# Kernel optimization log

Measured on AMD Instinct MI355X. Metric: run time of the kernel, lower is better.

Reference implementation:

```python
"""Hybrid decoder layer: macaron SwiGLU FFNs around a parallel-branch token mixer.

Per layer (pre-RMSNorm, plain residual adds):
  x = x + 0.5 * SwiGLU_1(RMSNorm(x))
  h = RMSNorm(x)
  p = h @ W_in   (single combined projection; columns partitioned into
                  [short-conv b,c,u | rwkv7 r,k,v,decay-lora-down,iclr-lora-down,gate-lora-down | branch gates gA,gB])
  branch A (gated short conv): yA = W_outA( b * causal_dwconv3( c * u ) )
  branch B (RWKV-7 time mix) : token shift, data-dependent decay, vector-valued
                               delta-rule state S_t = S diag(w) + (S(-kk)) (kk*a)^T + v k^T
                               yB = W_outB( (GroupNorm(S r) + bonus) * g )
  x = x + W_o( sigmoid(gA) * yA + sigmoid(gB) * yB )
  x = x + 0.5 * SwiGLU_2(RMSNorm(x))
Final RMSNorm.
Input x: (BATCH, SEQ, D_MODEL) float32. Output: (BATCH, SEQ, D_MODEL).
"""
import jax, jax.numpy as jnp
from jax import lax

D_MODEL = 1024
BATCH = 2
SEQ = 8192
DEPTH = 1

D_CONV = D_MODEL // 2
CONV_W = 3
D_RWKV = D_MODEL // 2
HEAD_SIZE = 64
N_HEADS = D_RWKV // HEAD_SIZE
DECAY_LORA = 64
ICLR_LORA = 64
GATE_LORA = 128
GN_EPS = 64e-5
D_FF = 2816
RMS_EPS = 1e-6

COLS_A = 3 * D_CONV
COLS_B = 3 * D_RWKV + DECAY_LORA + ICLR_LORA + GATE_LORA
COLS_G = 2 * D_MODEL
COLS_IN = COLS_A + COLS_B + COLS_G
SPLIT_B = [D_RWKV, 2 * D_RWKV, 3 * D_RWKV, 3 * D_RWKV + DECAY_LORA, 3 * D_RWKV + DECAY_LORA + ICLR_LORA]


def rms_norm(x, g):
    xf = x.astype(jnp.float32)
    y = xf * lax.rsqrt(jnp.mean(xf * xf, axis=-1, keepdims=True) + RMS_EPS)
    return (y * g.astype(jnp.float32)).astype(x.dtype)


def swiglu(x, w_gate, w_up, w_down):
    return (jax.nn.silu(x @ w_gate) * (x @ w_up)) @ w_down


def token_shift(p):
    return jnp.pad(p, ((0, 0), (1, 0), (0, 0)))[:, :-1]


def causal_dwconv(u, w):
    return lax.conv_general_dilated(
        u, w[:, None, :].astype(u.dtype), window_strides=(1,),
        padding=[(CONV_W - 1, 0)], dimension_numbers=("NWC", "WIO", "NWC"),
        feature_group_count=u.shape[-1])


def wkv7_scan(r, w, k, v, a, b):
    bsz, _, h, n = r.shape

    def step(S, inp):
        r_t, w_t, k_t, v_t, a_t, b_t = inp
        sa = jnp.einsum("bhvk,bhk->bhv", S, a_t)
        S = S * w_t[:, :, None, :] + sa[..., None] * b_t[:, :, None, :] + v_t[..., None] * k_t[:, :, None, :]
        y = jnp.einsum("bhvk,bhk->bhv", S, r_t)
        return S, y

    xs = tuple(jnp.moveaxis(t, 1, 0) for t in (r, w, k, v, a, b))
    S0 = jnp.zeros((bsz, h, n, n), jnp.float32)
    _, ys = lax.scan(step, S0, xs)
    return jnp.moveaxis(ys, 0, 1)


def setup_inputs(seed: int = 0) -> dict:
    key = jax.random.key(seed)
    ks = iter(jax.random.split(key, 40))
    f32 = jnp.float32

    def nrm(shape, scale):
        return jax.random.normal(next(ks), shape, f32) * scale

    def gain(shape):
        return 1.0 + 0.01 * jax.random.normal(next(ks), shape, f32)

    L = DEPTH
    return {
        "x": jax.random.normal(next(ks), (BATCH, SEQ, D_MODEL), f32),
        "ffn1_norm": gain((L, D_MODEL)),
        "ffn1_w_gate": nrm((L, D_MODEL, D_FF), D_MODEL ** -0.5),
        "ffn1_w_up": nrm((L, D_MODEL, D_FF), D_MODEL ** -0.5),
        "ffn1_w_down": nrm((L, D_FF, D_MODEL), D_FF ** -0.5),
        "mix_norm": gain((L, D_MODEL)),
        "w_in": nrm((L, D_MODEL, COLS_IN), D_MODEL ** -0.5),
        "conv_w": nrm((L, CONV_W, D_CONV), CONV_W ** -0.5),
        "w_out_a": nrm((L, D_CONV, D_MODEL), D_CONV ** -0.5),
        "mu_b": jax.random.uniform(next(ks), (L, COLS_B), f32),
        "w0": nrm((L, D_RWKV), 0.5) - 0.5,
        "w_decay_up": nrm((L, DECAY_LORA, D_RWKV), 0.5 * DECAY_LORA ** -0.5),
        "a0": nrm((L, D_RWKV), 0.1),
        "w_iclr_up": nrm((L, ICLR_LORA, D_RWKV), ICLR_LORA ** -0.5),
        "w_gate_up": nrm((L, GATE_LORA, D_RWKV), GATE_LORA ** -0.5),
        "k_k": 0.85 + nrm((L, D_RWKV), 0.05),
        "k_a": 1.0 + nrm((L, D_RWKV), 0.05),
        "r_k": nrm((L, N_HEADS, HEAD_SIZE), 0.1),
        "ln_x_w": gain((L, D_RWKV)),
        "ln_x_b": nrm((L, D_RWKV), 0.01),
        "w_out_b": nrm((L, D_RWKV, D_MODEL), D_RWKV ** -0.5),
        "w_o": nrm((L, D_MODEL, D_MODEL), D_MODEL ** -0.5),
        "ffn2_norm": gain((L, D_MODEL)),
        "ffn2_w_gate": nrm((L, D_MODEL, D_FF), D_MODEL ** -0.5),
        "ffn2_w_up": nrm((L, D_MODEL, D_FF), D_MODEL ** -0.5),
        "ffn2_w_down": nrm((L, D_FF, D_MODEL), D_FF ** -0.5),
        "final_norm": gain((D_MODEL,)),
    }


def token_mixer(h, w_in, conv_w, w_out_a, mu_b, w0, w_decay_up, a0, w_iclr_up,
                w_gate_up, k_k, k_a, r_k, ln_x_w, ln_x_b, w_out_b, w_o):
    bsz, t, _ = h.shape
    f32 = jnp.float32
    p = h @ w_in
    pa, pb, pg = jnp.split(p, [COLS_A, COLS_A + COLS_B], axis=-1)

    b_gate, c_gate, u = jnp.split(pa, 3, axis=-1)
    y_a = (b_gate * causal_dwconv(c_gate * u, conv_w)) @ w_out_a

    pb = pb + (token_shift(pb) - pb) * mu_b
    r, k, v, xw, xa, xg = jnp.split(pb, SPLIT_B, axis=-1)
    w_log = -jax.nn.softplus(-(w0 + jnp.tanh(xw) @ w_decay_up)) - 0.5
    decay = jnp.exp(-jnp.exp(w_log.astype(f32)))
    iclr = jax.nn.sigmoid(a0 + xa @ w_iclr_up)
    g = jax.nn.sigmoid(xg) @ w_gate_up

    def heads(z):
        return z.astype(f32).reshape(bsz, t, N_HEADS, HEAD_SIZE)

    kk = heads(k * k_k)
    kk = kk / jnp.maximum(jnp.sqrt(jnp.sum(kk * kk, axis=-1, keepdims=True)), 1e-12)
    k = k * (1.0 + (iclr - 1.0) * k_a)
    rh, kh, vh, ah = heads(r), heads(k), heads(v), heads(iclr)
    y = wkv7_scan(rh, heads(decay), kh, vh, -kk, kk * ah)

    mu = jnp.mean(y, axis=-1, keepdims=True)
    var = jnp.mean(jnp.square(y - mu), axis=-1, keepdims=True)
    y = (y - mu) * lax.rsqrt(var + GN_EPS)
    y = (y * ln_x_w.astype(f32).reshape(N_HEADS, HEAD_SIZE)
         + ln_x_b.astype(f32).reshape(N_HEADS, HEAD_SIZE))
    y = y + jnp.sum(rh * kh * r_k.astype(f32), axis=-1, keepdims=True) * vh
    y = y.reshape(bsz, t, D_RWKV).astype(h.dtype)
    y_b = (y * g) @ w_out_b

    g_a, g_b = jnp.split(pg, 2, axis=-1)
    merged = jax.nn.sigmoid(g_a) * y_a + jax.nn.sigmoid(g_b) * y_b
    return merged @ w_o


def reference(x, ffn1_norm, ffn1_w_gate, ffn1_w_up, ffn1_w_down, mix_norm, w_in,
              conv_w, w_out_a, mu_b, w0, w_decay_up, a0, w_iclr_up, w_gate_up,
              k_k, k_a, r_k, ln_x_w, ln_x_b, w_out_b, w_o, ffn2_norm,
              ffn2_w_gate, ffn2_w_up, ffn2_w_down, final_norm):
    for l in range(DEPTH):
        x = x + 0.5 * swiglu(rms_norm(x, ffn1_norm[l]), ffn1_w_gate[l], ffn1_w_up[l], ffn1_w_down[l])
        x = x + token_mixer(rms_norm(x, mix_norm[l]), w_in[l], conv_w[l], w_out_a[l], mu_b[l],
                            w0[l], w_decay_up[l], a0[l], w_iclr_up[l], w_gate_up[l],
                            k_k[l], k_a[l], r_k[l], ln_x_w[l], ln_x_b[l], w_out_b[l], w_o[l])
        x = x + 0.5 * swiglu(rms_norm(x, ffn2_norm[l]), ffn2_w_gate[l], ffn2_w_up[l], ffn2_w_down[l])
    return rms_norm(x, final_norm)
```

## Files before the change

kernel.hip:

```cpp
#include <hip/hip_runtime.h>
#include <hip/hip_cooperative_groups.h>
#include <cstdio>
#include <cstdint>
namespace cg = cooperative_groups;

#ifndef MK_PER_PHASE
#define MK_PER_PHASE 0
#endif
#ifndef PROBE_REPMASK
#define PROBE_REPMASK 0
#endif
#define PROBE_SYNCREP 1
#define PROBE_PBDRY 0
constexpr int NWAVES = 8;
constexpr int T = 8192, D = 1024, M = 16384, FF = 2816, NPH = 16;
constexpr size_t MiB = 1u << 20;
constexpr size_t WS_W1GU = 1 * MiB, WS_W1D = 12 * MiB, WS_W2GU = 17 * MiB + MiB / 2, WS_W2D = 28 * MiB + MiB / 2, WS_WIN = 34 * MiB, WS_WOA = 44 * MiB + MiB / 2,
                 WS_WOB = 45 * MiB + MiB / 2, WS_WO = 46 * MiB + MiB / 2, WS_WL = 48 * MiB + MiB / 2;
constexpr size_t WS_XB = 50 * MiB, WS_SSQ0 = 82 * MiB, WS_SSQ1 = 83 * MiB, WS_SSQ2 = 84 * MiB, WS_R = 85 * MiB;
constexpr size_t WS_HID = WS_R, WS_PA = WS_R, WS_PB = WS_R + 48 * MiB, WS_ZA = WS_R + 104 * MiB, WS_LIN = WS_R + 120 * MiB, WS_NS = WS_R + 128 * MiB, WS_ZB = WS_R + 144 * MiB;
constexpr size_t WS_LOGW = WS_R, WS_ICLR = WS_R + 16 * MiB, WS_GG = WS_R + 32 * MiB;
constexpr size_t WS_PC = WS_W1GU;
constexpr size_t WS_SG = WS_R, WS_MRG = WS_R + 64 * MiB;
constexpr size_t WS_END = WS_R + 160 * MiB;
// ... 268 lines not shown
        if constexpr (ALIGN_EPI) { if (wr == 1) PG8_BAR; }
    }
    PG8_WAIT_V(0);
    if constexpr (!ALIGN_EPI) { if (wr == 0) PG8_BAR; }
    PG8_BAR;
    if constexpr (Epi::AFTER_DRAIN) { E.fused(acc, cur, wr, wc, fr, fq, lds, wid, lane); S.done(cur); }
#undef PG8_SA
#undef PG8_SB
#undef PG8_STAGE
#undef PG8_LDA
#undef PG8_LDB
#undef PG8_MMA
#undef PG8_WAIT_V
#undef PG8_WAIT_L
#undef PG8_BAR
#undef PG8_SCHED
}
}
struct Args { const float* in[27]; float* out; unsigned char* ws; int ph_lo, ph_hi; };

__device__ __forceinline__ void transpose_item(const float* W, int K, int N, bf16* WT, const float* gain, int il, LAS float* scr, int item, int lane) {
    const int nblk = N / 32, kb = item / nblk, nb = item % nblk, k0 = 64 * kb, n0 = 32 * nb;
#pragma unroll 8
    for (int i = 0; i < 32; ++i) { const int kk = 2 * i + (lane >> 5); float v = W[(size_t)(k0 + kk) * N + n0 + (lane & 31)]; if (gain) v *= gain[k0 + kk]; scr[kk * 33 + (lane & 31)] = v; }
    LDS_WAIT(); asm volatile("" ::: "memory");
    const int drow0 = il ? (((n0 >> 7) << 8) + (n0 & 127) + (il == 2 ? 128 : 0)) : n0;
    const int c = lane & 7;
#pragma unroll
    for (int j = 0; j < 4; ++j) { const int n = (lane >> 3) + 8 * j; const LAS float* s = scr + (8 * c) * 33 + n;
        v4u o; o.x = pk2(s[0 * 33], s[1 * 33]); o.y = pk2(s[2 * 33], s[3 * 33]); o.z = pk2(s[4 * 33], s[5 * 33]); o.w = pk2(s[6 * 33], s[7 * 33]);
        *(v4u*)(WT + (size_t)(drow0 + n) * K + k0 + 8 * c) = o; }
    LDS_WAIT(); asm volatile("" ::: "memory");
}
__device__ __forceinline__ void phase_prologue(tab_t tab, LAS unsigned char* lds, int tid, int lane, int wave) {
    asm volatile("" : "+v"(lane), "+v"(tid));
    unsigned char* ws = WSP();
    LAS float* scr = (LAS float*)(lds + wave * 16384);
    const int G = gridDim.x, gw = blockIdx.x * NWAVES + wave, NGW = G * NWAVES;
    constexpr int I_GU = (D / 64) * (FF / 32), I_DN = (FF / 64) * (D / 32), I_IN = (D / 64) * (5376 / 32), I_OA = (512 / 64) * (D / 32), I_O = (D / 64) * (D / 32);
    constexpr int NITEMS = 4 * I_GU + 2 * I_DN + I_IN + 2 * I_OA + I_O;
    for (int it = gw; it < NITEMS; it += NGW) {
        int r = it;
        if (r < I_GU) { transpose_item(INP(2), D, FF, (bf16*)(ws + WS_W1GU), INP(1), 1, scr, r, lane); continue; } r -= I_GU;
        if (r < I_GU) { transpose_item(INP(3), D, FF, (bf16*)(ws + WS_W1GU), INP(1), 2, scr, r, lane); continue; } r -= I_GU;
        if (r < I_DN) { transpose_item(INP(4), FF, D, (bf16*)(ws + WS_W1D), nullptr, 0, scr, r, lane); continue; } r -= I_DN;
        if (r < I_GU) { transpose_item(INP(23), D, FF, (bf16*)(ws + WS_W2GU), INP(22), 1, scr, r, lane); continue; } r -= I_GU;
        if (r < I_GU) { transpose_item(INP(24), D, FF, (bf16*)(ws + WS_W2GU), INP(22), 2, scr, r, lane); continue; } r -= I_GU;
        if (r < I_DN) { transpose_item(INP(25), FF, D, (bf16*)(ws + WS_W2D), nullptr, 0, scr, r, lane); continue; } r -= I_DN;
        if (r < I_IN) { transpose_item(INP(6), D, 5376, (bf16*)(ws + WS_WIN), INP(5), 0, scr, r, lane); continue; } r -= I_IN;
        if (r < I_OA) { transpose_item(INP(8), 512, D, (bf16*)(ws + WS_WOA), nullptr, 0, scr, r, lane); continue; } r -= I_OA;
        if (r < I_OA) { transpose_item(INP(20), 512, D, (bf16*)(ws + WS_WOB), nullptr, 0, scr, r, lane); continue; } r -= I_OA;
        transpose_item(INP(21), D, D, (bf16*)(ws + WS_WO), nullptr, 0, scr, r, lane);
    }
    { bf16* WL = (bf16*)(ws + WS_WL); const float* wdu = INP(11); const float* wiu = INP(13); const float* wgu = INP(14);
      for (int idx = blockIdx.x * 512 + tid; idx < 1536 * 256; idx += G * 512) {
          const int n = idx >> 8, kc = idx & 255; float v = 0.f;
          if (n < 512) { if (kc < 64) v = wdu[kc * 512 + n]; }
          else if (n < 1024) { if (kc >= 64 && kc < 128) v = wiu[(kc - 64) * 512 + (n - 512)]; }
          else { if (kc >= 128) v = wgu[(kc - 128) * 512 + (n - 1024)]; }
          WL[idx] = (bf16)f2bf(v); } }
    { const float* x = INP(0); bf16* xb = (bf16*)(ws + WS_XB); float* ssq0 = (float*)(ws + WS_SSQ0);
      for (int m = gw; m < M; m += NGW) {
          const f32x4* xr = (const f32x4*)(x + (size_t)m * D) + lane; f32x4 v[4]; float s = 0.f;
#pragma unroll
          for (int j = 0; j < 4; ++j) { v[j] = xr[64 * j]; s += (v[j][0] * v[j][0] + v[j][1] * v[j][1]) + (v[j][2] * v[j][2] + v[j][3] * v[j][3]); }
          s = wave_sum(s);
          unsigned long long* o8 = (unsigned long long*)(xb + (size_t)m * D) + lane;
#pragma unroll
          for (int j = 0; j < 4; ++j) o8[64 * j] = (unsigned long long)pk2(v[j][0], v[j][1]) | ((unsigned long long)pk2(v[j][2], v[j][3]) << 32);
          if (lane < 16) ssq0[(size_t)m * 16 + lane] = (lane == 0) ? s : 0.f;
      } }
}

__device__ __forceinline__ void ld8(const bf16* p, float (&v)[8]) {
    const v4u w = *(const v4u*)p;
    v[0] = __uint_as_float(w.x << 16); v[1] = __uint_as_float(w.x & 0xffff0000u); v[2] = __uint_as_float(w.y << 16); v[3] = __uint_as_float(w.y & 0xffff0000u);
    v[4] = __uint_as_float(w.z << 16); v[5] = __uint_as_float(w.z & 0xffff0000u); v[6] = __uint_as_float(w.w << 16); v[7] = __uint_as_float(w.w & 0xffff0000u);
}
__device__ __forceinline__ void st8(bf16* p, const float (&v)[8]) {
    v4u w; w.x = pk2(v[0], v[1]); w.y = pk2(v[2], v[3]); w.z = pk2(v[4], v[5]); w.w = pk2(v[6], v[7]); *(v4u*)p = w;
}
__device__ __forceinline__ void phase_prep(tab_t tab, int tid) {
    asm volatile("" : "+v"(tid));
    unsigned char* ws = WSP();
    const bf16* PA = (const bf16*)(ws + WS_PA); const bf16* PB = (const bf16*)(ws + WS_PB);
// ... 18 lines not shown
#pragma unroll
        for (int j = 0; j < 8; ++j) acc[j] *= bb[j];
        st8(ZA + (size_t)m * 512 + c0, acc);
    }
    for (int it = gt; it < M * 32; it += NT) {
        const int m = it >> 5, c0 = (it & 31) * 8, t = m & (T - 1);
        float x[8], xp[8];
        const bf16* row = PB + (size_t)m * 1792 + 1536 + c0;
        ld8(row, x);
        if (t >= 1) ld8(row - 1792, xp); else {
#pragma unroll
            for (int j = 0; j < 8; ++j) xp[j] = 0.f; }
#pragma unroll
        for (int j = 0; j < 8; ++j) { float v = x[j] + (xp[j] - x[j]) * mu[1536 + c0 + j]; x[j] = (c0 < 64) ? tanhf_(v) : ((c0 < 128) ? v : sigmf(v)); }
        st8(LIN + (size_t)m * 256 + c0, x);
    }
}

struct ScanCtx {
    const bf16* PB; const bf16* LOGW; const bf16* ICLR; const bf16* GG; bf16* ZB; float* PC; float* NS;
    const float* mu; const float* k_k; const float* k_a; const float* r_k; const float* lnw; const float* lnb;
};
template <int CTRL> __device__ __forceinline__ float dppx(float x) {
    const int xi = __builtin_bit_cast(int, x);
    return __builtin_bit_cast(float, __builtin_amdgcn_update_dpp(xi, xi, CTRL, 0xF, 0xF, false));
}
__device__ __forceinline__ float wave_sum_dpp(float v) {
    v += dppx<0xB1>(v); v += dppx<0x4E>(v); v += dppx<0x141>(v); v += dppx<0x140>(v);
    const int vi = __builtin_bit_cast(int, v);
    const float s0 = __builtin_bit_cast(float, __builtin_amdgcn_readlane(vi, 0)), s1 = __builtin_bit_cast(float, __builtin_amdgcn_readlane(vi, 16));
    const float s2 = __builtin_bit_cast(float, __builtin_amdgcn_readlane(vi, 32)), s3 = __builtin_bit_cast(float, __builtin_amdgcn_readlane(vi, 48));
    return (s0 + s1) + (s2 + s3);
}
struct Raw8 { unsigned r[8], k[8], v[8], lw[8], ic[8]; };
__device__ __forceinline__ void load_raw(const ScanCtx& X, int mb, int hc, Raw8& q) {
#pragma unroll
    for (int s = 0; s < 8; ++s) {
        const bf16* row = X.PB + (size_t)(mb + s) * 1792;
        q.r[s] = row[hc]; q.k[s] = row[512 + hc]; q.v[s] = row[1024 + hc];
        q.lw[s] = X.LOGW[(size_t)(mb + s) * 512 + hc]; q.ic[s] = X.ICLR[(size_t)(mb + s) * 512 + hc];
    }
}
template <int MODE>
__device__ __forceinline__ void scan_task(const ScanCtx& X, int cid, LAS float* wl, int lane) {
    asm volatile("" : "+v"(lane));
    const int bh = cid >> 6, c = cid & 63, b = bh >> 3, h = bh & 7;
    const int m0 = b * T + c * 128;
    const int rg = lane >> 2, ks = lane & 3;
    const int hc = h * 64 + lane;
    float S[4][16];
#pragma unroll
    for (int i = 0; i < 4; ++i)
#pragma unroll
        for (int e = 0; e < 16; ++e) S[i][e] = (MODE == 0 && (rg * 4 + i) == (ks * 16 + e)) ? 1.f : 0.f;
    if (MODE == 2 && c > 0) {
        const float* src = X.NS + (size_t)(cid - 1) * 4096;
#pragma unroll
        for (int i = 0; i < 4; ++i)
#pragma unroll
            for (int q = 0; q < 4; ++q) { const f32x4 v = *(const f32x4*)(src + (rg * 4 + i) * 64 + ks * 16 + q * 4); S[i][4 * q] = v[0]; S[i][4 * q + 1] = v[1]; S[i][4 * q + 2] = v[2]; S[i][4 * q + 3] = v[3]; }
    }
    const float mu_r = X.mu[hc], mu_k = X.mu[512 + hc], mu_v = X.mu[1024 + hc];
    const float kk_c = X.k_k[hc], ka_c = X.k_a[hc], rk_c = X.r_k[hc], lnw = X.lnw[hc], lnb = X.lnb[hc];
    LAS float* LA = wl; LAS float* LW = wl + 512; LAS float* LB = wl + 1024; LAS float* LK = wl + 1536; LAS float* LR = wl + 2048; LAS float* LV = wl + 2560; LAS float* LY = wl + 3072; LAS float* LBon = wl + 3584;
    float rp = 0.f, kp = 0.f, vp = 0.f;
    if (c > 0) { const bf16* row = X.PB + (size_t)(m0 - 1) * 1792; rp = bf2f(row[hc]); kp = bf2f(row[512 + hc]); vp = bf2f(row[1024 + hc]); }
    Raw8 cur; load_raw(X, m0, hc, cur);
    for (int sub = 0; sub < 16; ++sub) {
        const int mb = m0 + sub * 8;
#pragma unroll
        for (int s = 0; s < 8; ++s) {
            const float rc = __uint_as_float(cur.r[s] << 16), kc = __uint_as_float(cur.k[s] << 16), vc = __uint_as_float(cur.v[s] << 16);
            const float r = rc + (rp - rc) * mu_r, k = kc + (kp - kc) * mu_k, v = vc + (vp - vc) * mu_v;
            rp = rc; kp = kc; vp = vc;
            const float lw = __uint_as_float(cur.lw[s] << 16), ic = __uint_as_float(cur.ic[s] << 16);
            float kk = k * kk_c; const float n2 = wave_sum_dpp(kk * kk); kk = kk * rsqrtf(fmaxf(n2, 1e-24f));
            const float k2 = k * (1.0f + (ic - 1.0f) * ka_c);
            LA[s * 64 + lane] = -kk; LW[s * 64 + lane] = __expf(lw); LB[s * 64 + lane] = kk * ic;
            if (MODE >= 1) { LK[s * 64 + lane] = k2; LV[s * 64 + lane] = v; }
            if (MODE == 2) { LR[s * 64 + lane] = r; const float bon = wave_sum_dpp(r * k2 * rk_c); if (lane == 0) LBon[s] = bon; }
        }
        if (sub < 15) load_raw(X, mb + 8, hc, cur);
        unsigned gq[8];
        if (MODE == 2) {
#pragma unroll
            for (int s = 0; s < 8; ++s) gq[s] = X.GG[(size_t)(mb + s) * 512 + hc];
        }
        asm volatile("s_waitcnt lgkmcnt(0)" ::: "memory"); __builtin_amdgcn_wave_barrier();
#pragma nounroll
        for (int s = 0; s < 8; ++s) {
            f32x4 a4[4], w4[4], b4[4], k4[4], r4[4]; f32x4 vv = (f32x4){0.f, 0.f, 0.f, 0.f};
#pragma unroll
            for (int q = 0; q < 4; ++q) { a4[q] = *(const LAS f32x4*)(LA + s * 64 + ks * 16 + 4 * q); w4[q] = *(const LAS f32x4*)(LW + s * 64 + ks * 16 + 4 * q); b4[q] = *(const LAS f32x4*)(LB + s * 64 + ks * 16 + 4 * q); }
            if (MODE >= 1) {
#pragma unroll
                for (int q = 0; q < 4; ++q) k4[q] = *(const LAS f32x4*)(LK + s * 64 + ks * 16 + 4 * q);
                vv = *(const LAS f32x4*)(LV + s * 64 + rg * 4);
            }
            if (MODE == 2) {
#pragma unroll
                for (int q = 0; q < 4; ++q) r4[q] = *(const LAS f32x4*)(LR + s * 64 + ks * 16 + 4 * q);
            }
            float sa[4];
#pragma unroll
            for (int i = 0; i < 4; ++i) {
                float p[4];
#pragma unroll
                for (int q = 0; q < 4; ++q) p[q] = (S[i][4 * q] * a4[q][0] + S[i][4 * q + 1] * a4[q][1]) + (S[i][4 * q + 2] * a4[q][2] + S[i][4 * q + 3] * a4[q][3]);
                sa[i] = quad_sum((p[0] + p[1]) + (p[2] + p[3]));
            }
#pragma unroll
            for (int i = 0; i < 4; ++i)
#pragma unroll
                for (int q = 0; q < 4; ++q)
#pragma unroll
                    for (int j = 0; j < 4; ++j) {
                        float t = S[i][4 * q + j] * w4[q][j] + sa[i] * b4[q][j];
                        if (MODE >= 1) t += vv[i] * k4[q][j];
                        S[i][4 * q + j] = t;
                    }
            if (MODE == 2) {
                f32x4 y;
#pragma unroll
                for (int i = 0; i < 4; ++i) {
                    float p[4];
#pragma unroll
                    for (int q = 0; q < 4; ++q) p[q] = (S[i][4 * q] * r4[q][0] + S[i][4 * q + 1] * r4[q][1]) + (S[i][4 * q + 2] * r4[q][2] + S[i][4 * q + 3] * r4[q][3]);
                    y[i] = quad_sum((p[0] + p[1]) + (p[2] + p[3]));
                }
                if (ks == 0) *(LAS f32x4*)(LY + s * 64 + rg * 4) = y;
            }
        }
        if (MODE == 2) {
            asm volatile("s_waitcnt lgkmcnt(0)" ::: "memory"); __builtin_amdgcn_wave_barrier();
#pragma unroll
            for (int s = 0; s < 8; ++s) {
                const int m = mb + s;
                const float y = LY[s * 64 + lane];
                const float mean = wave_sum_dpp(y) * (1.0f / 64.0f); const float d = y - mean; const float var = wave_sum_dpp(d * d) * (1.0f / 64.0f);
                float yn = d * rsqrtf(var + 64e-5f) * lnw + lnb;
                yn += LBon[s] * LV[s * 64 + lane];
                const float g = __uint_as_float(gq[s] << 16);
                X.ZB[(size_t)m * 512 + hc] = (bf16)f2bf(yn * g);
            }
        }
        asm volatile("s_waitcnt lgkmcnt(0)" ::: "memory"); __builtin_amdgcn_wave_barrier();
    }
    if (MODE <= 1) {
        float* dst = (MODE == 0 ? X.PC : X.NS) + (size_t)cid * 4096;
#pragma unroll
        for (int i = 0; i < 4; ++i)
#pragma unroll
            for (int q = 0; q < 4; ++q) *(f32x4*)(dst + (rg * 4 + i) * 64 + ks * 16 + q * 4) = (f32x4){S[i][4 * q], S[i][4 * q + 1], S[i][4 * q + 2], S[i][4 * q + 3]};
    }
}
struct PbBuf { float p[16]; float n[4]; };
__device__ __forceinline__ void pb_load(const ScanCtx& X, int bh, int c, int half, int rb, int cb, int l16, int lq, PbBuf& q) {
    const float* P = X.PC + (size_t)(bh * 64 + c) * 4096; const float* N = X.NS + (size_t)(bh * 64 + c) * 4096;
#pragma unroll
    for (int kk = 0; kk < 16; ++kk) q.p[kk] = P[(4 * kk + lq) * 64 + cb * 16 + l16];
#pragma unroll
    for (int r = 0; r < 4; ++r) q.n[r] = N[(32 * half + rb * 16 + 4 * lq + r) * 64 + cb * 16 + l16];
}
__device__ __forceinline__ void pb_step(const ScanCtx& X, LAS float* Ss, int bh, int c, int half, int rb, int cb, int l16, int lq, const PbBuf& q, bool store) {
    f32x4 acc = (f32x4){q.n[0], q.n[1], q.n[2], q.n[3]};
    float av[16];
#pragma unroll
    for (int kk = 0; kk < 16; ++kk) av[kk] = Ss[(rb * 16 + l16) * 68 + 4 * kk + lq];
#pragma unroll
    for (int kk = 0; kk < 16; ++kk) acc = __builtin_amdgcn_mfma_f32_16x16x4f32(av[kk], q.p[kk], acc, 0, 0, 0);
    asm volatile("s_waitcnt lgkmcnt(0)" ::: "memory"); __builtin_amdgcn_s_barrier(); asm volatile("" ::: "memory");
    float* N = X.NS + (size_t)(bh * 64 + c) * 4096;
#pragma unroll
    for (int r = 0; r < 4; ++r) { Ss[(rb * 16 + 4 * lq + r) * 68 + cb * 16 + l16] = acc[r]; if (store) N[(32 * half + rb * 16 + 4 * lq + r) * 64 + cb * 16 + l16] = acc[r]; }
    asm volatile("s_waitcnt lgkmcnt(0)" ::: "memory"); __builtin_amdgcn_s_barrier(); asm volatile("" ::: "memory");
}
__device__ __forceinline__ void scan_pass_b(const ScanCtx& X, LAS unsigned char* lds, int wb, int tid, int lane, int wave, bool store) {
    asm volatile("" : "+v"(lane), "+v"(tid));
    LAS float* Ss = (LAS float*)lds;
    for (int i = tid; i < 32 * 68; i += 512) Ss[i] = 0.f;
    __syncthreads();
    const int bh = wb >> 1, half = wb & 1, rb = wave >> 2, cb = wave & 3, l16 = lane & 15, lq = lane >> 4;
    PbBuf q0, q1, q2;
    pb_load(X, bh, 0, half, rb, cb, l16, lq, q0); pb_load(X, bh, 1, half, rb, cb, l16, lq, q1); pb_load(X, bh, 2, half, rb, cb, l16, lq, q2);
    for (int c = 0; c < 63; c += 3) {
        pb_step(X, Ss, bh, c, half, rb, cb, l16, lq, q0, store); if (c + 3 < 63) pb_load(X, bh, c + 3, half, rb, cb, l16, lq, q0);
        pb_step(X, Ss, bh, c + 1, half, rb, cb, l16, lq, q1, store); if (c + 4 < 63) pb_load(X, bh, c + 4, half, rb, cb, l16, lq, q1);
        pb_step(X, Ss, bh, c + 2, half, rb, cb, l16, lq, q2, store); if (c + 5 < 63) pb_load(X, bh, c + 5, half, rb, cb, l16, lq, q2);
    }
}

__device__ __forceinline__ void phase_final(tab_t tab, int lane, int wave) {
    asm volatile("" : "+v"(lane));
    float* out = OUTP(); const float* g = INP(26);
    const int gw = blockIdx.x * NWAVES + wave, NGW = gridDim.x * NWAVES;
    f32x4 gv[4];
#pragma unroll
    for (int j = 0; j < 4; ++j) gv[j] = ((const f32x4*)g)[lane + 64 * j];
    for (int m = gw; m < M; m += NGW) {
        f32x4* xr = (f32x4*)(out + (size_t)m * D) + lane; f32x4 v[4]; float s = 0.f;
#pragma unroll
        for (int j = 0; j < 4; ++j) { v[j] = xr[64 * j]; s += (v[j][0] * v[j][0] + v[j][1] * v[j][1]) + (v[j][2] * v[j][2] + v[j][3] * v[j][3]); }
        const float rs = rsqrtf(wave_sum(s) * (1.0f / D) + 1e-6f);
#pragma unroll
        for (int j = 0; j < 4; ++j) xr[64 * j] = v[j] * rs * gv[j];
    }
}

#define RLX_AGENT __ATOMIC_RELAXED, __HIP_MEMORY_SCOPE_AGENT
#define XB_TMO      128
#define XB_XCNT(j)  (256  + 64 * (j))
#define XB_XSUB(j)  (1280 + 64 * (j))
#define XB_XGEN(j)  (2304 + 64 * (j))
#define XB_TOP      3328
#define XB_TOPGEN   3392
#define XCD_BAR_WORDS 3456
#define XB_SPIN_CAP (1u << 18)

__device__ __forceinline__ unsigned xb_ld(unsigned* p)              { return __hip_atomic_load(p, __ATOMIC_RELAXED, __HIP_MEMORY_SCOPE_AGENT); }
__device__ __forceinline__ unsigned xb_add(unsigned* p, unsigned v) { return __hip_atomic_fetch_add(p, v, __ATOMIC_RELAXED, __HIP_MEMORY_SCOPE_AGENT); }
__device__ __forceinline__ unsigned xb_xcc_id() { return (unsigned)__builtin_amdgcn_s_getreg((3 << 11) | 20) & 0xFu; }
#define XB_SPIN(cond, bar) do { unsigned _sp = 0; while (cond) { __builtin_amdgcn_s_sleep(1); \
// ... 50 lines not shown
        }
    }
    __syncthreads();
}

__device__ __forceinline__ ScanCtx make_scan_ctx(tab_t tab) {
    unsigned char* ws = WSP();
    ScanCtx X; X.PB = (const bf16*)(ws + WS_PB); X.LOGW = (const bf16*)(ws + WS_LOGW); X.ICLR = (const bf16*)(ws + WS_ICLR); X.GG = (const bf16*)(ws + WS_GG); X.ZB = (bf16*)(ws + WS_ZB);
    X.PC = (float*)(ws + WS_PC); X.NS = (float*)(ws + WS_NS); X.mu = INP(9); X.k_k = INP(15); X.k_a = INP(16); X.r_k = INP(17); X.lnw = INP(18); X.lnb = INP(19);
    return X;
}
__global__ void __launch_bounds__(NWAVES * 64, 2) fwd(Args a) {
    extern __shared__ __attribute__((aligned(16))) unsigned char lds_raw[];
    LAS unsigned char* lds = (LAS unsigned char*)lds_raw;
    const int tid = threadIdx.x, lane = tid & 63, wave = __builtin_amdgcn_readfirstlane(tid >> 6);
    const int G = gridDim.x;
    { LAS unsigned long long* tw = (LAS unsigned long long*)(lds + TAB_OFF);
      if (tid == 0) {
#pragma unroll
          for (int i = 0; i < 27; ++i) tw[i] = (unsigned long long)a.in[i];
          tw[27] = (unsigned long long)a.out; tw[28] = (unsigned long long)a.ws; }
      if (tid < 2) ((LAS unsigned*)(lds + MISC_OFF))[tid] = 0u;
      __syncthreads(); }
    (void)xcd_barrier_post((unsigned*)a.ws + CW_BAR, (volatile LAS unsigned*)(lds + MISC_OFF));
    const tab_t tab = (tab_t)(lds + TAB_OFF);
    const int ph_lo = a.ph_lo, ph_hi = a.ph_hi;

    for (int p = ph_lo; p < ph_hi; ++p) {
      for (int rep = 0; rep <= ((PROBE_REPMASK >> p) & 1); ++rep) {
        pg8::Gemm g{nullptr, nullptr, M, 0, 0}; bool isg = false;
        switch (p) {
        case 0: phase_prologue(tab, lds, tid, lane, wave); break;
        case 4: phase_prep(tab, tid); break;
        case 6: { const ScanCtx X = make_scan_ctx(tab); LAS float* wl = (LAS float*)lds + wave * SCAN_WAVE_FLOATS;
                  for (int task = wave * G + (int)blockIdx.x; task < 2048; task += NWAVES * G) { if (task < 1024) scan_task<0>(X, task, wl, lane); else scan_task<1>(X, task - 1024, wl, lane); } } break;
        case 7: if (blockIdx.x < 32) { const ScanCtx X = make_scan_ctx(tab); for (int dr = PROBE_PBDRY; dr >= 0; --dr) { scan_pass_b(X, lds, (int)blockIdx.x, tid, lane, wave, dr == 0); __syncthreads(); } } break;
        case 8: { const ScanCtx X = make_scan_ctx(tab); LAS float* wl = (LAS float*)lds + wave * SCAN_WAVE_FLOATS;
                  for (int task = wave * G + (int)blockIdx.x; task < 1024; task += NWAVES * G) scan_task<2>(X, task, wl, lane); } break;
        case 15: phase_final(tab, lane, wave); break;
        default: {
            unsigned char* ws = WSP(); isg = true;
            const size_t aoff = (p == 2 || p == 14) ? WS_HID : (p == 5) ? WS_LIN : (p == 10) ? WS_ZA : (p == 11) ? WS_ZB : (p == 12) ? WS_MRG : WS_XB;
            const size_t boff = (p == 1) ? WS_W1GU : (p == 2) ? WS_W1D : (p == 3) ? WS_WIN : (p == 5) ? WS_WL : (p == 9) ? (WS_WIN + (size_t)3328 * D * 2) : (p == 10) ? WS_WOA : (p == 11) ? WS_WOB : (p == 12) ? WS_WO : (p == 13) ? WS_W2GU : WS_W2D;
            const int N = (p == 1 || p == 13) ? 2 * FF : (p == 3) ? 3328 : (p == 5) ? 1536 : (p == 9) ? 2048 : D;
            const int K = (p == 2 || p == 14) ? FF : (p == 5) ? 256 : (p == 10 || p == 11) ? 512 : D;
            g = pg8::Gemm{(const bf16*)(ws + aoff), (const bf16*)(ws + boff), M, N, K}; } break;
        }
        if (isg) { pg8::Epi E{p, tab}; pg8::StaticOrder S; S.init(M, g.N, G, (int)blockIdx.x); pg8::gemm_phase<pg8::Epi, pg8::StaticOrder, true, true>(lds, g, S, E); }
      }
        if (p + 1 < ph_hi) { for (int sr = 0; sr < PROBE_SYNCREP; ++sr) {
            if (ph_hi > NPH) { __syncthreads(); cg::this_grid().sync(); }
            else { XcdBarrier bar; bar.bar = (unsigned*)WSP() + CW_BAR; bar.x = xb_xcc_id(); bar.st = (volatile LAS unsigned*)(lds + MISC_OFF); xcd_barrier(bar); } } }
    }
}

extern "C" void kernel_launch(void* const* d_in, const int* in_sizes, int n_in, void* d_out, int out_size, void* d_ws, size_t ws_size, hipStream_t stream) {
    static int grid = 0;
    if (grid == 0) {
        if (n_in != 27 || in_sizes[0] != M * D || out_size != M * D || ws_size < WS_END) { fprintf(stderr, "kernel_launch: unexpected shapes (n_in %d, in0 %d, out %d, ws %zu)\n", n_in, n_in > 0 ? in_sizes[0] : -1, out_size, ws_size); grid = -1; return; }
        int dev = 0, cus = 0, per_cu = 0;
        if (hipGetDevice(&dev) != hipSuccess || hipDeviceGetAttribute(&cus, hipDeviceAttributeMultiprocessorCount, dev) != hipSuccess) { grid = -1; return; }
        if (hipFuncSetAttribute((const void*)fwd, hipFuncAttributeMaxDynamicSharedMemorySize, LDS_BYTES) != hipSuccess) { fprintf(stderr, "kernel_launch: hipFuncSetAttribute failed\n"); grid = -1; return; }
        if (hipOccupancyMaxActiveBlocksPerMultiprocessor(&per_cu, (const void*)fwd, NWAVES * 64, LDS_BYTES) != hipSuccess || per_cu < 1) { fprintf(stderr, "kernel_launch: occupancy query says %d blocks per CU\n", per_cu); per_cu = 1; }
        (void)hipGetLastError();
        grid = cus * 1;
    }
    if (grid < 0) return;
    if (hipMemsetAsync(d_ws, 0, CTL_ZERO_BYTES, stream) != hipSuccess) { fprintf(stderr, "kernel_launch: hipMemsetAsync failed\n"); return; }
    Args a{};
    for (int i = 0; i < 27; ++i) a.in[i] = (const float*)d_in[i];
    a.out = (float*)d_out; a.ws = (unsigned char*)d_ws;
// ... 10 lines not shown
```

Measured before the change: 1.552 ms.

## Split scan chunks across wave pairs and overlap weight transposes with pass B

Each scan chunk is now handled by two waves sharing LDS with block barriers. In the first pass the two waves run the identity and plain chunk scans together, and in the third pass they split the state rows in half, with packed f32x2 math. The sequential cross-chunk pass B now double-buffers its LDS state, which drops one barrier per step and the repeat loop. The FFN2 and output-projection weight transposes move out of the prologue and run on the idle blocks while pass B executes. The aim is to cut per-wave serial latency in the scans and hide the transpose cost, at the price of more block-level barriers and idle lanes when chunk counts don't divide evenly.

```diff
diff --git a/kernel.hip b/kernel.hip
--- a/kernel.hip
+++ b/kernel.hip
@@ -324,25 +324,35 @@
         *(v4u*)(WT + (size_t)(drow0 + n) * K + k0 + 8 * c) = o; }
     LDS_WAIT(); asm volatile("" ::: "memory");
 }
+__device__ __forceinline__ void weights_set1(tab_t tab, LAS unsigned char* lds, int lane, int wave, int gw, int NGW) {
+    asm volatile("" : "+v"(lane));
+    unsigned char* ws = WSP();
+    LAS float* scr = (LAS float*)(lds + wave * 16384);
+    constexpr int I_GU = (D / 64) * (FF / 32), I_DN = (FF / 64) * (D / 32), I_OA = (512 / 64) * (D / 32), I_O = (D / 64) * (D / 32);
+    constexpr int NITEMS = 2 * I_GU + I_DN + 2 * I_OA + I_O;
+    for (int it = gw; it < NITEMS; it += NGW) {
+        int r = it;
+        if (r < I_GU) { transpose_item(INP(23), D, FF, (bf16*)(ws + WS_W2GU), INP(22), 1, scr, r, lane); continue; } r -= I_GU;
+        if (r < I_GU) { transpose_item(INP(24), D, FF, (bf16*)(ws + WS_W2GU), INP(22), 2, scr, r, lane); continue; } r -= I_GU;
+        if (r < I_DN) { transpose_item(INP(25), FF, D, (bf16*)(ws + WS_W2D), nullptr, 0, scr, r, lane); continue; } r -= I_DN;
+        if (r < I_OA) { transpose_item(INP(8), 512, D, (bf16*)(ws + WS_WOA), nullptr, 0, scr, r, lane); continue; } r -= I_OA;
+        if (r < I_OA) { transpose_item(INP(20), 512, D, (bf16*)(ws + WS_WOB), nullptr, 0, scr, r, lane); continue; } r -= I_OA;
+        transpose_item(INP(21), D, D, (bf16*)(ws + WS_WO), nullptr, 0, scr, r, lane);
+    }
+}
 __device__ __forceinline__ void phase_prologue(tab_t tab, LAS unsigned char* lds, int tid, int lane, int wave) {
     asm volatile("" : "+v"(lane), "+v"(tid));
     unsigned char* ws = WSP();
     LAS float* scr = (LAS float*)(lds + wave * 16384);
     const int G = gridDim.x, gw = blockIdx.x * NWAVES + wave, NGW = G * NWAVES;
-    constexpr int I_GU = (D / 64) * (FF / 32), I_DN = (FF / 64) * (D / 32), I_IN = (D / 64) * (5376 / 32), I_OA = (512 / 64) * (D / 32), I_O = (D / 64) * (D / 32);
-    constexpr int NITEMS = 4 * I_GU + 2 * I_DN + I_IN + 2 * I_OA + I_O;
+    constexpr int I_GU = (D / 64) * (FF / 32), I_DN = (FF / 64) * (D / 32), I_IN = (D / 64) * (5376 / 32);
+    constexpr int NITEMS = 2 * I_GU + I_DN + I_IN;
     for (int it = gw; it < NITEMS; it += NGW) {
         int r = it;
         if (r < I_GU) { transpose_item(INP(2), D, FF, (bf16*)(ws + WS_W1GU), INP(1), 1, scr, r, lane); continue; } r -= I_GU;
         if (r < I_GU) { transpose_item(INP(3), D, FF, (bf16*)(ws + WS_W1GU), INP(1), 2, scr, r, lane); continue; } r -= I_GU;
         if (r < I_DN) { transpose_item(INP(4), FF, D, (bf16*)(ws + WS_W1D), nullptr, 0, scr, r, lane); continue; } r -= I_DN;
-        if (r < I_GU) { transpose_item(INP(23), D, FF, (bf16*)(ws + WS_W2GU), INP(22), 1, scr, r, lane); continue; } r -= I_GU;
-        if (r < I_GU) { transpose_item(INP(24), D, FF, (bf16*)(ws + WS_W2GU), INP(22), 2, scr, r, lane); continue; } r -= I_GU;
-        if (r < I_DN) { transpose_item(INP(25), FF, D, (bf16*)(ws + WS_W2D), nullptr, 0, scr, r, lane); continue; } r -= I_DN;
-        if (r < I_IN) { transpose_item(INP(6), D, 5376, (bf16*)(ws + WS_WIN), INP(5), 0, scr, r, lane); continue; } r -= I_IN;
-        if (r < I_OA) { transpose_item(INP(8), 512, D, (bf16*)(ws + WS_WOA), nullptr, 0, scr, r, lane); continue; } r -= I_OA;
-        if (r < I_OA) { transpose_item(INP(20), 512, D, (bf16*)(ws + WS_WOB), nullptr, 0, scr, r, lane); continue; } r -= I_OA;
-        transpose_item(INP(21), D, D, (bf16*)(ws + WS_WO), nullptr, 0, scr, r, lane);
+        transpose_item(INP(6), D, 5376, (bf16*)(ws + WS_WIN), INP(5), 0, scr, r, lane);
     }
     { bf16* WL = (bf16*)(ws + WS_WL); const float* wdu = INP(11); const float* wiu = INP(13); const float* wgu = INP(14);
       for (int idx = blockIdx.x * 512 + tid; idx < 1536 * 256; idx += G * 512) {
@@ -427,162 +437,182 @@
     const float s2 = __builtin_bit_cast(float, __builtin_amdgcn_readlane(vi, 32)), s3 = __builtin_bit_cast(float, __builtin_amdgcn_readlane(vi, 48));
     return (s0 + s1) + (s2 + s3);
 }
-struct Raw8 { unsigned r[8], k[8], v[8], lw[8], ic[8]; };
-__device__ __forceinline__ void load_raw(const ScanCtx& X, int mb, int hc, Raw8& q) {
-#pragma unroll
-    for (int s = 0; s < 8; ++s) {
-        const bf16* row = X.PB + (size_t)(mb + s) * 1792;
-        q.r[s] = row[hc]; q.k[s] = row[512 + hc]; q.v[s] = row[1024 + hc];
-        q.lw[s] = X.LOGW[(size_t)(mb + s) * 512 + hc]; q.ic[s] = X.ICLR[(size_t)(mb + s) * 512 + hc];
-    }
-}
-template <int MODE>
-__device__ __forceinline__ void scan_task(const ScanCtx& X, int cid, LAS float* wl, int lane) {
+typedef float f32x2 __attribute__((ext_vector_type(2)));
+#define LBAR() do { asm volatile("s_waitcnt lgkmcnt(0)" ::: "memory"); __builtin_amdgcn_s_barrier(); asm volatile("" ::: "memory"); } while (0)
+struct Raw4 { unsigned r[5], k[5], v[5], lw[4], ic[4]; };
+__device__ __forceinline__ void load_raw4(const ScanCtx& X, int ms, bool prev_valid, int hc, Raw4& q) {
+#pragma unroll
+    for (int j = 0; j < 5; ++j) {
+        const int m = (j == 0 && !prev_valid) ? ms : (ms - 1 + j);
+        const bf16* row = X.PB + (size_t)m * 1792;
+        q.r[j] = row[hc]; q.k[j] = row[512 + hc]; q.v[j] = row[1024 + hc];
+    }
+    if (!prev_valid) { q.r[0] = 0u; q.k[0] = 0u; q.v[0] = 0u; }
+#pragma unroll
+    for (int j = 0; j < 4; ++j) { q.lw[j] = X.LOGW[(size_t)(ms + j) * 512 + hc]; q.ic[j] = X.ICLR[(size_t)(ms + j) * 512 + hc]; }
+}
+template <int PASS, int MODE>
+__device__ __forceinline__ void scan_pair(const ScanCtx& X, int cid, bool active, int role, LAS float* pl, int lane) {
     asm volatile("" : "+v"(lane));
+    constexpr int R = (PASS == 0) ? 4 : 2;
     const int bh = cid >> 6, c = cid & 63, b = bh >> 3, h = bh & 7;
     const int m0 = b * T + c * 128;
     const int rg = lane >> 2, ks = lane & 3;
     const int hc = h * 64 + lane;
-    float S[4][16];
-#pragma unroll
-    for (int i = 0; i < 4; ++i)
-#pragma unroll
-        for (int e = 0; e < 16; ++e) S[i][e] = (MODE == 0 && (rg * 4 + i) == (ks * 16 + e)) ? 1.f : 0.f;
-    if (MODE == 2 && c > 0) {
+    const int row0 = (PASS == 0) ? rg * 4 : role * 32 + rg * 2;
+    f32x2 S[R][8];
+#pragma unroll
+    for (int i = 0; i < R; ++i)
+#pragma unroll
+        for (int j = 0; j < 8; ++j) { S[i][j].x = (MODE == 0 && (row0 + i) == (ks * 16 + 2 * j)) ? 1.f : 0.f; S[i][j].y = (MODE == 0 && (row0 + i) == (ks * 16 + 2 * j + 1)) ? 1.f : 0.f; }
+    if (MODE == 2 && c > 0 && active) {
         const float* src = X.NS + (size_t)(cid - 1) * 4096;
 #pragma unroll
-        for (int i = 0; i < 4; ++i)
-#pragma unroll
-            for (int q = 0; q < 4; ++q) { const f32x4 v = *(const f32x4*)(src + (rg * 4 + i) * 64 + ks * 16 + q * 4); S[i][4 * q] = v[0]; S[i][4 * q + 1] = v[1]; S[i][4 * q + 2] = v[2]; S[i][4 * q + 3] = v[3]; }
+        for (int i = 0; i < R; ++i)
+#pragma unroll
+            for (int q = 0; q < 4; ++q) { const f32x4 v = *(const f32x4*)(src + (row0 + i) * 64 + ks * 16 + q * 4); S[i][2 * q] = (f32x2){v[0], v[1]}; S[i][2 * q + 1] = (f32x2){v[2], v[3]}; }
     }
     const float mu_r = X.mu[hc], mu_k = X.mu[512 + hc], mu_v = X.mu[1024 + hc];
     const float kk_c = X.k_k[hc], ka_c = X.k_a[hc], rk_c = X.r_k[hc], lnw = X.lnw[hc], lnb = X.lnb[hc];
-    LAS float* LA = wl; LAS float* LW = wl + 512; LAS float* LB = wl + 1024; LAS float* LK = wl + 1536; LAS float* LR = wl + 2048; LAS float* LV = wl + 2560; LAS float* LY = wl + 3072; LAS float* LBon = wl + 3584;
-    float rp = 0.f, kp = 0.f, vp = 0.f;
-    if (c > 0) { const bf16* row = X.PB + (size_t)(m0 - 1) * 1792; rp = bf2f(row[hc]); kp = bf2f(row[512 + hc]); vp = bf2f(row[1024 + hc]); }
-    Raw8 cur; load_raw(X, m0, hc, cur);
+    LAS float* LA = pl; LAS float* LW = pl + 512; LAS float* LB = pl + 1024; LAS float* LK = pl + 1536; LAS float* LR = pl + 2048; LAS float* LV = pl + 2560; LAS float* LY = pl + 3072; LAS float* LBon = pl + 3584;
+    const int s0 = role * 4;
+    Raw4 cur;
+    if (active) load_raw4(X, m0 + s0, !(c == 0 && role == 0), hc, cur);
     for (int sub = 0; sub < 16; ++sub) {
         const int mb = m0 + sub * 8;
-#pragma unroll
-        for (int s = 0; s < 8; ++s) {
-            const float rc = __uint_as_float(cur.r[s] << 16), kc = __uint_as_float(cur.k[s] << 16), vc = __uint_as_float(cur.v[s] << 16);
-            const float r = rc + (rp - rc) * mu_r, k = kc + (kp - kc) * mu_k, v = vc + (vp - vc) * mu_v;
-            rp = rc; kp = kc; vp = vc;
-            const float lw = __uint_as_float(cur.lw[s] << 16), ic = __uint_as_float(cur.ic[s] << 16);
-            float kk = k * kk_c; const float n2 = wave_sum_dpp(kk * kk); kk = kk * rsqrtf(fmaxf(n2, 1e-24f));
-            const float k2 = k * (1.0f + (ic - 1.0f) * ka_c);
-            LA[s * 64 + lane] = -kk; LW[s * 64 + lane] = __expf(lw); LB[s * 64 + lane] = kk * ic;
-            if (MODE >= 1) { LK[s * 64 + lane] = k2; LV[s * 64 + lane] = v; }
-            if (MODE == 2) { LR[s * 64 + lane] = r; const float bon = wave_sum_dpp(r * k2 * rk_c); if (lane == 0) LBon[s] = bon; }
-        }
-        if (sub < 15) load_raw(X, mb + 8, hc, cur);
-        unsigned gq[8];
-        if (MODE == 2) {
-#pragma unroll
-            for (int s = 0; s < 8; ++s) gq[s] = X.GG[(size_t)(mb + s) * 512 + hc];
-        }
-        asm volatile("s_waitcnt lgkmcnt(0)" ::: "memory"); __builtin_amdgcn_wave_barrier();
-#pragma nounroll
-        for (int s = 0; s < 8; ++s) {
-            f32x4 a4[4], w4[4], b4[4], k4[4], r4[4]; f32x4 vv = (f32x4){0.f, 0.f, 0.f, 0.f};
-#pragma unroll
-            for (int q = 0; q < 4; ++q) { a4[q] = *(const LAS f32x4*)(LA + s * 64 + ks * 16 + 4 * q); w4[q] = *(const LAS f32x4*)(LW + s * 64 + ks * 16 + 4 * q); b4[q] = *(const LAS f32x4*)(LB + s * 64 + ks * 16 + 4 * q); }
-            if (MODE >= 1) {
-#pragma unroll
-                for (int q = 0; q < 4; ++q) k4[q] = *(const LAS f32x4*)(LK + s * 64 + ks * 16 + 4 * q);
-                vv = *(const LAS f32x4*)(LV + s * 64 + rg * 4);
+        unsigned gq[4];
+        if (active) {
+#pragma unroll
+            for (int j = 0; j < 4; ++j) {
+                const int s = s0 + j;
+                const float rc = __uint_as_float(cur.r[j + 1] << 16), kc = __uint_as_float(cur.k[j + 1] << 16), vc = __uint_as_float(cur.v[j + 1] << 16);
+                const float rp = __uint_as_float(cur.r[j] << 16), kp = __uint_as_float(cur.k[j] << 16), vp = __uint_as_float(cur.v[j] << 16);
+                const float r = rc + (rp - rc) * mu_r, k = kc + (kp - kc) * mu_k, v = vc + (vp - vc) * mu_v;
+                const float lw = __uint_as_float(cur.lw[j] << 16), ic = __uint_as_float(cur.ic[j] << 16);
+                float kk = k * kk_c; const float n2 = wave_sum_dpp(kk * kk); kk = kk * rsqrtf(fmaxf(n2, 1e-24f));
+                const float k2 = k * (1.0f + (ic - 1.0f) * ka_c);
+                LA[s * 64 + lane] = -kk; LW[s * 64 + lane] = __expf(lw); LB[s * 64 + lane] = kk * ic; LK[s * 64 + lane] = k2; LV[s * 64 + lane] = v;
+                if (MODE == 2) { LR[s * 64 + lane] = r; const float bon = wave_sum_dpp(r * k2 * rk_c); if (lane == 0) LBon[s] = bon; }
             }
+            if (sub < 15) load_raw4(X, mb + 8 + s0, true, hc, cur);
             if (MODE == 2) {
 #pragma unroll
-                for (int q = 0; q < 4; ++q) r4[q] = *(const LAS f32x4*)(LR + s * 64 + ks * 16 + 4 * q);
-            }
-            float sa[4];
-#pragma unroll
-            for (int i = 0; i < 4; ++i) {
-                float p[4];
-#pragma unroll
-                for (int q = 0; q < 4; ++q) p[q] = (S[i][4 * q] * a4[q][0] + S[i][4 * q + 1] * a4[q][1]) + (S[i][4 * q + 2] * a4[q][2] + S[i][4 * q + 3] * a4[q][3]);
-                sa[i] = quad_sum((p[0] + p[1]) + (p[2] + p[3]));
-            }
-#pragma unroll
-            for (int i = 0; i < 4; ++i)
-#pragma unroll
-                for (int q = 0; q < 4; ++q)
-#pragma unroll
-                    for (int j = 0; j < 4; ++j) {
-                        float t = S[i][4 * q + j] * w4[q][j] + sa[i] * b4[q][j];
-                        if (MODE >= 1) t += vv[i] * k4[q][j];
-                        S[i][4 * q + j] = t;
-                    }
-            if (MODE == 2) {
-                f32x4 y;
-#pragma unroll
-                for (int i = 0; i < 4; ++i) {
-                    float p[4];
-#pragma unroll
-                    for (int q = 0; q < 4; ++q) p[q] = (S[i][4 * q] * r4[q][0] + S[i][4 * q + 1] * r4[q][1]) + (S[i][4 * q + 2] * r4[q][2] + S[i][4 * q + 3] * r4[q][3]);
-                    y[i] = quad_sum((p[0] + p[1]) + (p[2] + p[3]));
-                }
-                if (ks == 0) *(LAS f32x4*)(LY + s * 64 + rg * 4) = y;
+                for (int j = 0; j < 4; ++j) gq[j] = X.GG[(size_t)(mb + s0 + j) * 512 + hc];
             }
         }
-        if (MODE == 2) {
-            asm volatile("s_waitcnt lgkmcnt(0)" ::: "memory"); __builtin_amdgcn_wave_barrier();
-#pragma unroll
+        LBAR();
+        if (active) {
+#pragma nounroll
             for (int s = 0; s < 8; ++s) {
-                const int m = mb + s;
-                const float y = LY[s * 64 + lane];
-                const float mean = wave_sum_dpp(y) * (1.0f / 64.0f); const float d = y - mean; const float var = wave_sum_dpp(d * d) * (1.0f / 64.0f);
-                float yn = d * rsqrtf(var + 64e-5f) * lnw + lnb;
-                yn += LBon[s] * LV[s * 64 + lane];
-                const float g = __uint_as_float(gq[s] << 16);
-                X.ZB[(size_t)m * 512 + hc] = (bf16)f2bf(yn * g);
+                f32x2 a2[8], w2[8], b2[8], k2[8], r2[8]; float vv[R];
+#pragma unroll
+                for (int q = 0; q < 4; ++q) {
+                    const f32x4 ta = *(const LAS f32x4*)(LA + s * 64 + ks * 16 + 4 * q), tw = *(const LAS f32x4*)(LW + s * 64 + ks * 16 + 4 * q), tb = *(const LAS f32x4*)(LB + s * 64 + ks * 16 + 4 * q);
+                    a2[2 * q] = (f32x2){ta[0], ta[1]}; a2[2 * q + 1] = (f32x2){ta[2], ta[3]}; w2[2 * q] = (f32x2){tw[0], tw[1]}; w2[2 * q + 1] = (f32x2){tw[2], tw[3]}; b2[2 * q] = (f32x2){tb[0], tb[1]}; b2[2 * q + 1] = (f32x2){tb[2], tb[3]};
+                }
+                if (MODE >= 1) {
+#pragma unroll
+                    for (int q = 0; q < 4; ++q) { const f32x4 tk = *(const LAS f32x4*)(LK + s * 64 + ks * 16 + 4 * q); k2[2 * q] = (f32x2){tk[0], tk[1]}; k2[2 * q + 1] = (f32x2){tk[2], tk[3]}; }
+                    if (R == 4) { const f32x4 t = *(const LAS f32x4*)(LV + s * 64 + row0); vv[0] = t[0]; vv[1] = t[1]; vv[R - 2] = t[2]; vv[R - 1] = t[3]; }
+                    else { const f32x2 t = *(const LAS f32x2*)(LV + s * 64 + row0); vv[0] = t[0]; vv[1] = t[1]; }
+                }
+                if (MODE == 2) {
+#pragma unroll
+                    for (int q = 0; q < 4; ++q) { const f32x4 tr = *(const LAS f32x4*)(LR + s * 64 + ks * 16 + 4 * q); r2[2 * q] = (f32x2){tr[0], tr[1]}; r2[2 * q + 1] = (f32x2){tr[2], tr[3]}; }
+                }
+                float sa[R];
+#pragma unroll
+                for (int i = 0; i < R; ++i) {
+                    f32x2 p0 = S[i][0] * a2[0], p1 = S[i][1] * a2[1];
+#pragma unroll
+                    for (int j = 2; j < 8; j += 2) { p0 = S[i][j] * a2[j] + p0; p1 = S[i][j + 1] * a2[j + 1] + p1; }
+                    p0 = p0 + p1; sa[i] = quad_sum(p0.x + p0.y);
+                }
+#pragma unroll
+                for (int i = 0; i < R; ++i) {
+                    const f32x2 sa2 = (f32x2){sa[i], sa[i]};
+#pragma unroll
+                    for (int j = 0; j < 8; ++j) {
+                        f32x2 t = sa2 * b2[j] + S[i][j] * w2[j];
+                        if (MODE >= 1) { const f32x2 v2 = (f32x2){vv[i], vv[i]}; t = v2 * k2[j] + t; }
+                        S[i][j] = t;
+                    }
+                }
+                if (MODE == 2) {
+                    f32x2 y;
+#pragma unroll
+                    for (int i = 0; i < R; ++i) {
+                        f32x2 p0 = S[i][0] * r2[0], p1 = S[i][1] * r2[1];
+#pragma unroll
+                        for (int j = 2; j < 8; j += 2) { p0 = S[i][j] * r2[j] + p0; p1 = S[i][j + 1] * r2[j + 1] + p1; }
+                        p0 = p0 + p1; y[i & 1] = quad_sum(p0.x + p0.y);
+                    }
+                    if (ks == 0) *(LAS f32x2*)(LY + s * 64 + row0) = y;
+                }
             }
         }
-        asm volatile("s_waitcnt lgkmcnt(0)" ::: "memory"); __builtin_amdgcn_wave_barrier();
-    }
-    if (MODE <= 1) {
+        LBAR();
+        if (MODE == 2) {
+            if (active) {
+#pragma unroll
+                for (int j = 0; j < 4; ++j) {
+                    const int s = s0 + j, m = mb + s;
+                    const float y = LY[s * 64 + lane];
+                    const float mean = wave_sum_dpp(y) * (1.0f / 64.0f); const float d = y - mean; const float var = wave_sum_dpp(d * d) * (1.0f / 64.0f);
+                    float yn = d * rsqrtf(var + 64e-5f) * lnw + lnb;
+                    yn += LBon[s] * LV[s * 64 + lane];
+                    const float g = __uint_as_float(gq[j] << 16);
+                    X.ZB[(size_t)m * 512 + hc] = (bf16)f2bf(yn * g);
+                }
+            }
+            LBAR();
+        }
+    }
+    if (MODE <= 1 && active) {
         float* dst = (MODE == 0 ? X.PC : X.NS) + (size_t)cid * 4096;
 #pragma unroll
-        for (int i = 0; i < 4; ++i)
-#pragma unroll
-            for (int q = 0; q < 4; ++q) *(f32x4*)(dst + (rg * 4 + i) * 64 + ks * 16 + q * 4) = (f32x4){S[i][4 * q], S[i][4 * q + 1], S[i][4 * q + 2], S[i][4 * q + 3]};
+        for (int i = 0; i < R; ++i)
+#pragma unroll
+            for (int q = 0; q < 4; ++q) *(f32x4*)(dst + (row0 + i) * 64 + ks * 16 + q * 4) = (f32x4){S[i][2 * q].x, S[i][2 * q].y, S[i][2 * q + 1].x, S[i][2 * q + 1].y};
     }
 }
 struct PbBuf { float p[16]; float n[4]; };
 __device__ __forceinline__ void pb_load(const ScanCtx& X, int bh, int c, int half, int rb, int cb, int l16, int lq, PbBuf& q) {
-    const float* P = X.PC + (size_t)(bh * 64 + c) * 4096; const float* N = X.NS + (size_t)(bh * 64 + c) * 4096;
-#pragma unroll
-    for (int kk = 0; kk < 16; ++kk) q.p[kk] = P[(4 * kk + lq) * 64 + cb * 16 + l16];
-#pragma unroll
-    for (int r = 0; r < 4; ++r) q.n[r] = N[(32 * half + rb * 16 + 4 * lq + r) * 64 + cb * 16 + l16];
-}
-__device__ __forceinline__ void pb_step(const ScanCtx& X, LAS float* Ss, int bh, int c, int half, int rb, int cb, int l16, int lq, const PbBuf& q, bool store) {
+    const float* P = X.PC + (size_t)(bh * 64 + c) * 4096 + (16 * lq) * 64 + cb * 16 + l16; const float* N = X.NS + (size_t)(bh * 64 + c) * 4096 + (32 * half + rb * 16 + 4 * lq) * 64 + cb * 16 + l16;
+#pragma unroll
+    for (int kk = 0; kk < 16; ++kk) q.p[kk] = P[kk * 64];
+#pragma unroll
+    for (int r = 0; r < 4; ++r) q.n[r] = N[r * 64];
+}
+__device__ __forceinline__ void pb_step(const ScanCtx& X, LAS float* Sr, LAS float* Sw, int bh, int c, int half, int rb, int cb, int l16, int lq, const PbBuf& q) {
     f32x4 acc = (f32x4){q.n[0], q.n[1], q.n[2], q.n[3]};
-    float av[16];
-#pragma unroll
-    for (int kk = 0; kk < 16; ++kk) av[kk] = Ss[(rb * 16 + l16) * 68 + 4 * kk + lq];
-#pragma unroll
-    for (int kk = 0; kk < 16; ++kk) acc = __builtin_amdgcn_mfma_f32_16x16x4f32(av[kk], q.p[kk], acc, 0, 0, 0);
+    f32x4 av[4];
+#pragma unroll
+    for (int j = 0; j < 4; ++j) av[j] = *(const LAS f32x4*)(Sr + (rb * 16 + l16) * 68 + 16 * lq + 4 * j);
+#pragma unroll
+    for (int kk = 0; kk < 16; ++kk) acc = __builtin_amdgcn_mfma_f32_16x16x4f32(av[kk >> 2][kk & 3], q.p[kk], acc, 0, 0, 0);
+    float* N = X.NS + (size_t)(bh * 64 + c) * 4096 + (32 * half + rb * 16 + 4 * lq) * 64 + cb * 16 + l16;
+#pragma unroll
+    for (int r = 0; r < 4; ++r) { Sw[(rb * 16 + 4 * lq + r) * 68 + cb * 16 + l16] = acc[r]; N[r * 64] = acc[r]; }
     asm volatile("s_waitcnt lgkmcnt(0)" ::: "memory"); __builtin_amdgcn_s_barrier(); asm volatile("" ::: "memory");
-    float* N = X.NS + (size_t)(bh * 64 + c) * 4096;
-#pragma unroll
-    for (int r = 0; r < 4; ++r) { Ss[(rb * 16 + 4 * lq + r) * 68 + cb * 16 + l16] = acc[r]; if (store) N[(32 * half + rb * 16 + 4 * lq + r) * 64 + cb * 16 + l16] = acc[r]; }
-    asm volatile("s_waitcnt lgkmcnt(0)" ::: "memory"); __builtin_amdgcn_s_barrier(); asm volatile("" ::: "memory");
-}
-__device__ __forceinline__ void scan_pass_b(const ScanCtx& X, LAS unsigned char* lds, int wb, int tid, int lane, int wave, bool store) {
+}
+__device__ __forceinline__ void scan_pass_b(const ScanCtx& X, LAS unsigned char* lds, int wb, int tid, int lane, int wave) {
     asm volatile("" : "+v"(lane), "+v"(tid));
-    LAS float* Ss = (LAS float*)lds;
-    for (int i = tid; i < 32 * 68; i += 512) Ss[i] = 0.f;
+    LAS float* S0 = (LAS float*)lds; LAS float* S1 = S0 + 32 * 68;
+    for (int i = tid; i < 32 * 68; i += 512) S0[i] = 0.f;
     __syncthreads();
     const int bh = wb >> 1, half = wb & 1, rb = wave >> 2, cb = wave & 3, l16 = lane & 15, lq = lane >> 4;
     PbBuf q0, q1, q2;
     pb_load(X, bh, 0, half, rb, cb, l16, lq, q0); pb_load(X, bh, 1, half, rb, cb, l16, lq, q1); pb_load(X, bh, 2, half, rb, cb, l16, lq, q2);
-    for (int c = 0; c < 63; c += 3) {
-        pb_step(X, Ss, bh, c, half, rb, cb, l16, lq, q0, store); if (c + 3 < 63) pb_load(X, bh, c + 3, half, rb, cb, l16, lq, q0);
-        pb_step(X, Ss, bh, c + 1, half, rb, cb, l16, lq, q1, store); if (c + 4 < 63) pb_load(X, bh, c + 4, half, rb, cb, l16, lq, q1);
-        pb_step(X, Ss, bh, c + 2, half, rb, cb, l16, lq, q2, store); if (c + 5 < 63) pb_load(X, bh, c + 5, half, rb, cb, l16, lq, q2);
-    }
+    for (int c = 0; c < 60; c += 6) {
+        pb_step(X, S0, S1, bh, c, half, rb, cb, l16, lq, q0); pb_load(X, bh, c + 3, half, rb, cb, l16, lq, q0);
+        pb_step(X, S1, S0, bh, c + 1, half, rb, cb, l16, lq, q1); pb_load(X, bh, c + 4, half, rb, cb, l16, lq, q1);
+        pb_step(X, S0, S1, bh, c + 2, half, rb, cb, l16, lq, q2); pb_load(X, bh, c + 5, half, rb, cb, l16, lq, q2);
+        pb_step(X, S1, S0, bh, c + 3, half, rb, cb, l16, lq, q0); pb_load(X, bh, c + 6, half, rb, cb, l16, lq, q0);
+        pb_step(X, S0, S1, bh, c + 4, half, rb, cb, l16, lq, q1); pb_load(X, bh, c + 7, half, rb, cb, l16, lq, q1);
+        pb_step(X, S1, S0, bh, c + 5, half, rb, cb, l16, lq, q2); pb_load(X, bh, c + 8, half, rb, cb, l16, lq, q2);
+    }
+    pb_step(X, S0, S1, bh, 60, half, rb, cb, l16, lq, q0); pb_step(X, S1, S0, bh, 61, half, rb, cb, l16, lq, q1); pb_step(X, S0, S1, bh, 62, half, rb, cb, l16, lq, q2);
 }
 
 __device__ __forceinline__ void phase_final(tab_t tab, int lane, int wave) {
@@ -699,11 +729,15 @@
         switch (p) {
         case 0: phase_prologue(tab, lds, tid, lane, wave); break;
         case 4: phase_prep(tab, tid); break;
-        case 6: { const ScanCtx X = make_scan_ctx(tab); LAS float* wl = (LAS float*)lds + wave * SCAN_WAVE_FLOATS;
-                  for (int task = wave * G + (int)blockIdx.x; task < 2048; task += NWAVES * G) { if (task < 1024) scan_task<0>(X, task, wl, lane); else scan_task<1>(X, task - 1024, wl, lane); } } break;
-        case 7: if (blockIdx.x < 32) { const ScanCtx X = make_scan_ctx(tab); for (int dr = PROBE_PBDRY; dr >= 0; --dr) { scan_pass_b(X, lds, (int)blockIdx.x, tid, lane, wave, dr == 0); __syncthreads(); } } break;
-        case 8: { const ScanCtx X = make_scan_ctx(tab); LAS float* wl = (LAS float*)lds + wave * SCAN_WAVE_FLOATS;
-                  for (int task = wave * G + (int)blockIdx.x; task < 1024; task += NWAVES * G) scan_task<2>(X, task, wl, lane); } break;
+        case 6: { const ScanCtx X = make_scan_ctx(tab); const int pi = wave & 3, role = wave >> 2; LAS float* pl = (LAS float*)lds + pi * SCAN_WAVE_FLOATS;
+                  for (int base = 0; base < 1024; base += 4 * G) { const int cid = base + pi * G + (int)blockIdx.x; const bool act = cid < 1024;
+                      if (role == 0) scan_pair<0, 0>(X, act ? cid : 0, act, 0, pl, lane); else scan_pair<0, 1>(X, act ? cid : 0, act, 1, pl, lane); } } break;
+        case 7: if (blockIdx.x < 32) { const ScanCtx X = make_scan_ctx(tab); scan_pass_b(X, lds, (int)blockIdx.x, tid, lane, wave); }
+                else weights_set1(tab, lds, lane, wave, ((int)blockIdx.x - 32) * NWAVES + wave, (G - 32) * NWAVES);
+                break;
+        case 8: { const ScanCtx X = make_scan_ctx(tab); const int pi = wave & 3, role = wave >> 2; LAS float* pl = (LAS float*)lds + pi * SCAN_WAVE_FLOATS;
+                  for (int base = 0; base < 1024; base += 4 * G) { const int cid = base + pi * G + (int)blockIdx.x; const bool act = cid < 1024;
+                      scan_pair<1, 2>(X, act ? cid : 0, act, role, pl, lane); } } break;
         case 15: phase_final(tab, lane, wave); break;
         default: {
             unsigned char* ws = WSP(); isg = true;
```

Result: faster. 1.446 ms (-6.8%).
